# Optimization experiments

Hardware: AMD Instinct MI355X
Metric: run time of the kernel (lower is better)

Reference implementation:

```python
"""Hybrid streaming-encoder residual block (1 layer) with parallel gated token mixers.

Per layer:
  h = x + 1/2 * SwiGLU_1(RMSNorm(x))                         (macaron half-step FFN)
  n = RMSNorm(h)
  [zA | zB | gA | gB] = n @ W_in + b_in                      (single combined input projection)
  A: chunked spatial gating unit (gMLP): u, v = split(gelu(zA)); v = LN(v);
     per-head 128x128 chunk-causal position mixing s = (W_s * M) v + b_s; a = u * s
  B: multi-scale pooling (PoolFormer): 4 channel groups, trailing means over 2/4/8/16
     frames minus the frame itself, per-group linear map, per-channel scale
  y = sigmoid(gA) * (a @ W_brA) + sigmoid(gB) * (b @ W_brB)  (Griffin-style gated merge)
  h = h + y @ W_out
  h = h + 1/2 * SwiGLU_2(RMSNorm(h))
  out = RMSNorm(h)
Input x: (BATCH, SEQ, D_MODEL) float32. Output: (BATCH, SEQ, D_MODEL).
"""
import jax, jax.numpy as jnp
from jax import lax

D_MODEL = 2048
BATCH = 1
SEQ = 16384
DEPTH = 1

CHUNK = 64
SGU_BLOCK = 128
SGU_HEADS = 8
SGU_WIDTH = D_MODEL
SGU_HEAD_DIM = SGU_WIDTH // SGU_HEADS
POOL_WINDOWS = (2, 4, 8, 16)
POOL_GROUPS = len(POOL_WINDOWS)
POOL_WIDTH = D_MODEL
POOL_GROUP_DIM = POOL_WIDTH // POOL_GROUPS
N_BRANCHES = 2
D_FF = 5632
IN_COLS = 2 * SGU_WIDTH + POOL_WIDTH + N_BRANCHES * D_MODEL
RMS_EPS = 1e-6
LN_EPS = 1e-5


def _rmsnorm(x, g):
    xf = x.astype(jnp.float32)
    y = xf * lax.rsqrt(jnp.mean(xf * xf, axis=-1, keepdims=True) + RMS_EPS)
    return (y * g.astype(jnp.float32)).astype(x.dtype)


def _layernorm(x, g, b):
    xf = x.astype(jnp.float32)
    mu = jnp.mean(xf, axis=-1, keepdims=True)
    var = jnp.mean(jnp.square(xf - mu), axis=-1, keepdims=True)
    y = (xf - mu) * lax.rsqrt(var + LN_EPS)
    return (y * g.astype(jnp.float32) + b.astype(jnp.float32)).astype(x.dtype)


def _swiglu(x, w_in, w_out):
    gate, up = jnp.split(x @ w_in, 2, axis=-1)
    return (jax.nn.silu(gate) * up) @ w_out


def _spatial_gating(z, ln_g, ln_b, w_s, b_s):
    bsz, s_len, _ = z.shape
    u, v = jnp.split(jax.nn.gelu(z, approximate=False), 2, axis=-1)
    v = _layernorm(v, ln_g, ln_b)
    v = v.reshape(bsz, s_len // SGU_BLOCK, SGU_BLOCK, SGU_HEADS, SGU_HEAD_DIM)
    pos = jnp.arange(SGU_BLOCK)
    mask = (pos[None, :] // CHUNK) <= (pos[:, None] // CHUNK)
    w = w_s * mask.astype(w_s.dtype)[None]
    s = jnp.einsum('hij,bnjhd->bnihd', w, v) + b_s.T[:, :, None]
    return u * s.reshape(bsz, s_len, SGU_WIDTH)


def _multiscale_pool(p, pool_w, pool_scale):
    bsz, s_len, _ = p.shape
    pf = p.astype(jnp.float32)
    csum = jnp.concatenate([jnp.zeros((bsz, 1, POOL_WIDTH), jnp.float32),
                            jnp.cumsum(pf, axis=1)], axis=1)
    upper = csum[:, 1:]
    t = jnp.arange(s_len)
    outs = []
    for k, w in enumerate(POOL_WINDOWS):
        sl = slice(k * POOL_GROUP_DIM, (k + 1) * POOL_GROUP_DIM)
        lower = jnp.pad(csum[:, :s_len + 1 - w, sl], ((0, 0), (w - 1, 0), (0, 0)))
        cnt = jnp.minimum(t + 1, w).astype(jnp.float32)[None, :, None]
        outs.append((upper[..., sl] - lower) / cnt - pf[..., sl])
    pooled = jnp.stack(outs, axis=2).astype(p.dtype)
    mixed = jnp.einsum('bsgc,gcd->bsgd', pooled, pool_w)
    return mixed.reshape(bsz, s_len, POOL_WIDTH) * pool_scale


def setup_inputs(seed: int = 0) -> dict:
    key = jax.random.key(seed)
    ks = jax.random.split(key, 24)
    f32 = jnp.float32

    def nrm(k, shape, fan_in):
        return jax.random.normal(k, shape, f32) * (fan_in ** -0.5)

    def gain(k, shape):
        return 1.0 + 0.02 * jax.random.normal(k, shape, f32)

    return {
        "x": jax.random.normal(ks[0], (BATCH, SEQ, D_MODEL), f32),
        "ffn1_norm": gain(ks[1], (D_MODEL,)),
        "ffn1_w_in": nrm(ks[2], (D_MODEL, 2 * D_FF), D_MODEL),
        "ffn1_w_out": nrm(ks[3], (D_FF, D_MODEL), D_FF),
        "mix_norm": gain(ks[4], (D_MODEL,)),
        "w_in": nrm(ks[5], (D_MODEL, IN_COLS), D_MODEL),
        "b_in": 0.02 * jax.random.normal(ks[6], (IN_COLS,), f32),
        "sgu_ln_g": gain(ks[7], (SGU_WIDTH,)),
        "sgu_ln_b": 0.02 * jax.random.normal(ks[8], (SGU_WIDTH,), f32),
        "sgu_w_s": nrm(ks[9], (SGU_HEADS, SGU_BLOCK, SGU_BLOCK), SGU_BLOCK),
        "sgu_b_s": gain(ks[10], (SGU_HEADS, SGU_BLOCK)),
        "pool_w": nrm(ks[11], (POOL_GROUPS, POOL_GROUP_DIM, POOL_GROUP_DIM), POOL_GROUP_DIM),
        "pool_scale": gain(ks[12], (POOL_WIDTH,)),
        "w_branch_a": nrm(ks[13], (SGU_WIDTH, D_MODEL), SGU_WIDTH),
        "w_branch_b": nrm(ks[14], (POOL_WIDTH, D_MODEL), POOL_WIDTH),
        "w_out": nrm(ks[15], (D_MODEL, D_MODEL), D_MODEL),
        "ffn2_norm": gain(ks[16], (D_MODEL,)),
        "ffn2_w_in": nrm(ks[17], (D_MODEL, 2 * D_FF), D_MODEL),
        "ffn2_w_out": nrm(ks[18], (D_FF, D_MODEL), D_FF),
        "final_norm": gain(ks[19], (D_MODEL,)),
    }


def reference(x, ffn1_norm, ffn1_w_in, ffn1_w_out, mix_norm, w_in, b_in,
              sgu_ln_g, sgu_ln_b, sgu_w_s, sgu_b_s, pool_w, pool_scale,
              w_branch_a, w_branch_b, w_out, ffn2_norm, ffn2_w_in, ffn2_w_out,
              final_norm):
    h = x
    for _ in range(DEPTH):
        h = h + 0.5 * _swiglu(_rmsnorm(h, ffn1_norm), ffn1_w_in, ffn1_w_out)

        n = _rmsnorm(h, mix_norm)
        proj = n @ w_in + b_in
        o_a = 2 * SGU_WIDTH
        o_b = o_a + POOL_WIDTH
        z_a = proj[..., :o_a]
        z_b = proj[..., o_a:o_b]
        gate_a = jax.nn.sigmoid(proj[..., o_b:o_b + D_MODEL])
        gate_b = jax.nn.sigmoid(proj[..., o_b + D_MODEL:])

        y_a = _spatial_gating(z_a, sgu_ln_g, sgu_ln_b, sgu_w_s, sgu_b_s) @ w_branch_a
        y_b = _multiscale_pool(z_b, pool_w, pool_scale) @ w_branch_b
        merged = gate_a * y_a + gate_b * y_b
        h = h + merged @ w_out

        h = h + 0.5 * _swiglu(_rmsnorm(h, ffn2_norm), ffn2_w_in, ffn2_w_out)
    return _rmsnorm(h, final_norm).astype(x.dtype)
```

## Files before the change

kernel.hip:

```cpp
#include <hip/hip_runtime.h>
#include <hip/hip_cooperative_groups.h>
#include <cstdio>
#include <cstdint>
namespace cg = cooperative_groups;
namespace pg8 {
#define PG8_LAS __attribute__((address_space(3)))
typedef unsigned short bf16_t;
typedef short bf16x8 __attribute__((ext_vector_type(8)));
typedef float f32x4 __attribute__((ext_vector_type(4)));
typedef unsigned u32x4 __attribute__((ext_vector_type(4)));
constexpr int BM = 256, BK = 64, HALF = 128, HTB = HALF * BK * 2  , STAGE_BYTES = 8 * HTB, NXCD = 8, WGM = 8;

__host__ __device__ __forceinline__ int lds_byte(int r, int c) { const int st = (r >> 4) * 2 + (c >> 5), rr = r & 15, cc = c & 31, ob = rr * 64 + cc * 2; return st * 1024 + (ob ^ (((ob >> 9) & 1) << 5)); }
__host__ __device__ __forceinline__ void stage_rc(int b, int& R, int& C) { const int st = b / 1024, sb = b % 1024, swz = sb ^ (((sb >> 9) & 1) << 5); R = (st >> 1) * 16 + swz / 64; C = (st & 1) * 32 + (swz % 64) / 2; }
__host__ __device__ __forceinline__ int perm32(int rho) { const int n = rho >> 4, i = rho & 15; return 8 * (i >> 2) + 4 * n + (i & 3); }

struct Unit { int pm, pn; };
struct Gemm { const bf16_t* A; const bf16_t* Bt; int M, N, K, lda, ldb, gshift, gk; };

struct StaticOrder {
    int nM, nN, nwg, G, c;
    __host__ __device__ void init(int M, int N, int G_, int c_) { nM = M / BM; nN = N / BM; nwg = nM * nN; G = G_; c = c_; }
    __host__ __device__ bool next(int i, Unit& u) const {
        const long L = (long)i * G + c; if (L >= nwg) return false;
// ... 13 lines not shown
    f32x2 q = t * 0.5307027145f + (-0.7265760135f); q = q * t + 0.7107068705f; q = q * t + (-0.142248368f); q = q * t + 0.127414796f; q = q * t;
    const f32x2 s = (v * v) * (-0.72134752044f);
    f32x2 e; e.x = __builtin_amdgcn_exp2f(s.x); e.y = __builtin_amdgcn_exp2f(s.y);
    const f32x2 m = v * (q * e), r = v - m;
    f32x2 o; o.x = v.x < 0.f ? m.x : r.x; o.y = v.y < 0.f ? m.y : r.y; return o;
}

__device__ __forceinline__ float bf_lo(unsigned w) { return __uint_as_float(w << 16); }
__device__ __forceinline__ float bf_hi(unsigned w) { return __uint_as_float(w & 0xffff0000u); }
__device__ __forceinline__ float fast_sigmoid(float x) { return __builtin_amdgcn_rcpf(1.0f + __builtin_amdgcn_exp2f(x * -1.44269504089f)); }

__device__ __forceinline__ float row_rstd(const float* slots, int row, int fq) {
    const f32x4* sp = (const f32x4*)(slots + (size_t)row * 32 + fq * 8); const f32x4 a = sp[0], b = sp[1]; float q = ((a[0] + a[1]) + (a[2] + a[3])) + ((b[0] + b[1]) + (b[2] + b[3]));
    q += __shfl_xor(q, 16); q += __shfl_xor(q, 32); return 1.0f / sqrtf(q * (1.0f / 2048.0f) + 1e-6f);
}
__device__ __forceinline__ void row_rstd4(const float* slots, int row0, int fq, float (&rs)[4]) {
    f32x4 a[4], b[4];
#pragma unroll
    for (int m = 0; m < 4; ++m) { const f32x4* sp = (const f32x4*)(slots + (size_t)(row0 + 16 * m) * 32 + fq * 8); a[m] = sp[0]; b[m] = sp[1]; }
#pragma unroll
    for (int m = 0; m < 4; ++m) { float q = ((a[m][0] + a[m][1]) + (a[m][2] + a[m][3])) + ((b[m][0] + b[m][1]) + (b[m][2] + b[m][3]));
        q += __shfl_xor(q, 16); q += __shfl_xor(q, 32); rs[m] = 1.0f / sqrtf(q * (1.0f / 2048.0f) + 1e-6f); }
}
#define PG8_EPI_DRAIN() asm volatile("s_waitcnt vmcnt(0)" ::: "memory")
template <bool RS> struct EpiSwiglu {
    static constexpr bool PERM = true, AFTER_DRAIN = false;
    bf16_t* O; int ldc; const float* slots; const PG8_LAS float* rtab; int pm0;
    __device__ __forceinline__ void operator()(const f32x4 (&acc)[2][2][4][2], const Unit& u, int wr, int wc, int fr, int fq) const {
        const int row0 = u.pm * BM + wr * 64 + fr, col0 = u.pn * HALF + wc * 32 + 8 * fq;
#pragma unroll
        for (int ai = 0; ai < 2; ++ai) { float rs4[4] = {1.f, 1.f, 1.f, 1.f};
            if (RS) { if (u.pm == pm0) {
#pragma unroll
                for (int m = 0; m < 4; ++m) rs4[m] = rtab[wr * 64 + fr + ai * HALF + m * 16]; } else row_rstd4(slots, row0 + ai * HALF, fq, rs4); }
            u32x4 w[4];
#pragma unroll
            for (int m = 0; m < 4; ++m) {
                f32x4 g0 = acc[ai][0][m][0], g1 = acc[ai][0][m][1], u0 = acc[ai][1][m][0], u1 = acc[ai][1][m][1];
                if (RS) { const float rs = rs4[m]; g0 = g0 * rs; g1 = g1 * rs; u0 = u0 * rs; u1 = u1 * rs; }
#pragma unroll
                for (int j = 0; j < 4; ++j) { g0[j] = g0[j] * fast_sigmoid(g0[j]) * u0[j]; g1[j] = g1[j] * fast_sigmoid(g1[j]) * u1[j]; }
                w[m].x = cvt_pk_bf16(g0[0], g0[1]); w[m].y = cvt_pk_bf16(g0[2], g0[3]); w[m].z = cvt_pk_bf16(g1[0], g1[1]); w[m].w = cvt_pk_bf16(g1[2], g1[3]); }
            if (ai == 0) PG8_EPI_DRAIN();
#pragma unroll
            for (int m = 0; m < 4; ++m) *(u32x4*)(O + (size_t)(row0 + ai * HALF + m * 16) * ldc + col0) = w[m]; }
    }
};
template <bool NORM> struct EpiResid {
    static constexpr bool PERM = false, AFTER_DRAIN = false;
    const float* res; float* out; int ldc; float alpha; bf16_t* xn; float* slots;
    __device__ __forceinline__ void operator()(const f32x4 (&acc)[2][2][4][2], const Unit& u, int wr, int wc, int fr, int fq) const {
        const int row0 = u.pm * BM + wr * 64 + fr, col0 = u.pn * BM + wc * 32 + 4 * fq;
#pragma unroll
        for (int ai = 0; ai < 2; ++ai)
#pragma unroll
            for (int mp = 0; mp < 1; ++mp) { f32x4 r[4][2][2];
#pragma unroll
                for (int mm = 0; mm < 4; ++mm)
#pragma unroll
                    for (int bj = 0; bj < 2; ++bj)
#pragma unroll
                        for (int n = 0; n < 2; ++n) r[mm][bj][n] = *(const f32x4*)(res + (size_t)(row0 + ai * HALF + mm * 16) * ldc + col0 + bj * HALF + n * 16);
#pragma unroll
                for (int mm = 0; mm < 4; ++mm) { const int m = mm, row = row0 + ai * HALF + m * 16; const size_t off = (size_t)row * ldc + col0; float q = 0.f;
#pragma unroll
                    for (int bj = 0; bj < 2; ++bj)
#pragma unroll
                        for (int n = 0; n < 2; ++n) { const f32x4 o = r[mm][bj][n] + acc[ai][bj][m][n] * alpha; if (ai == 0 && mm == 0 && bj == 0 && n == 0) PG8_EPI_DRAIN(); *(f32x4*)(out + off + bj * HALF + n * 16) = o;
                            if (NORM) { q += (o[0] * o[0] + o[1] * o[1]) + (o[2] * o[2] + o[3] * o[3]); typedef unsigned u32x2 __attribute__((ext_vector_type(2)));
                                u32x2 w; w.x = cvt_pk_bf16(o[0], o[1]); w.y = cvt_pk_bf16(o[2], o[3]); *(u32x2*)(xn + off + bj * HALF + n * 16) = w; } }
                    if (NORM) { q += __shfl_xor(q, 16); q += __shfl_xor(q, 32); if (fq == 0) slots[(size_t)row * 32 + u.pn * 4 + wc] = q; } }
                asm volatile("" ::: "memory"); }
    }
};
struct EpiProj {
    static constexpr bool PERM = true, AFTER_DRAIN = false;
    bf16_t *U, *V, *ZB, *GA, *GB; const float* bias; float* stats; const float* slots; const PG8_LAS float* rtab; int pm0;
    __device__ __forceinline__ void operator()(const f32x4 (&acc)[2][2][4][2], const Unit& u, int wr, int wc, int fr, int fq) const {
        const int grp = u.pn >> 3, row0 = u.pm * BM + wr * 64 + fr, col0 = (u.pn & 7) * BM + wc * 32 + 8 * fq, bcol0 = u.pn * BM + wc * 32 + 8 * fq;
        bf16_t* base = grp == 0 ? U : grp == 1 ? V : grp == 2 ? ZB : grp == 3 ? GA : GB;
        f32x4 bv[2][2];
#pragma unroll
        for (int bj = 0; bj < 2; ++bj)
#pragma unroll
            for (int n = 0; n < 2; ++n) bv[bj][n] = *(const f32x4*)(bias + bcol0 + bj * HALF + 4 * n);
#pragma unroll
        for (int ai = 0; ai < 2; ++ai) { float rs4[4];
            if (u.pm == pm0) {
#pragma unroll
                for (int m = 0; m < 4; ++m) rs4[m] = rtab[wr * 64 + fr + ai * HALF + m * 16]; } else row_rstd4(slots, row0 + ai * HALF, fq, rs4);
#pragma unroll
            for (int m = 0; m < 4; ++m) { const int row = row0 + ai * HALF + m * 16; bf16_t* rowp = base + (size_t)row * 2048 + col0; float s = 0.f, q = 0.f; const float rs = rs4[m];
#pragma unroll
                for (int bj = 0; bj < 2; ++bj) { f32x4 v0 = acc[ai][bj][m][0] * rs + bv[bj][0], v1 = acc[ai][bj][m][1] * rs + bv[bj][1];
                    if (grp < 2) { f32x2 a = gelu_pk((f32x2){v0[0], v0[1]}), b = gelu_pk((f32x2){v0[2], v0[3]}), c = gelu_pk((f32x2){v1[0], v1[1]}), d = gelu_pk((f32x2){v1[2], v1[3]});
                        v0 = (f32x4){a.x, a.y, b.x, b.y}; v1 = (f32x4){c.x, c.y, d.x, d.y};
                        s += ((v0[0] + v0[1]) + (v0[2] + v0[3])) + ((v1[0] + v1[1]) + (v1[2] + v1[3]));
                        q += ((v0[0] * v0[0] + v0[1] * v0[1]) + (v0[2] * v0[2] + v0[3] * v0[3])) + ((v1[0] * v1[0] + v1[1] * v1[1]) + (v1[2] * v1[2] + v1[3] * v1[3])); }
                    else if (grp >= 3) {
#pragma unroll
                        for (int j = 0; j < 4; ++j) { v0[j] = fast_sigmoid(v0[j]); v1[j] = fast_sigmoid(v1[j]); } }
                    u32x4 w; w.x = cvt_pk_bf16(v0[0], v0[1]); w.y = cvt_pk_bf16(v0[2], v0[3]); w.z = cvt_pk_bf16(v1[0], v1[1]); w.w = cvt_pk_bf16(v1[2], v1[3]);
                    if (ai == 0 && m == 0 && bj == 0) PG8_EPI_DRAIN(); *(u32x4*)(rowp + bj * HALF) = w; }
                if (grp == 1) { s += __shfl_xor(s, 16); s += __shfl_xor(s, 32); q += __shfl_xor(q, 16); q += __shfl_xor(q, 32);
                    if (fq == 0) *(f32x2*)(stats + ((size_t)row * 32 + (u.pn & 7) * 4 + wc) * 2) = (f32x2){s, q}; } } }
    }
};
struct EpiScale {
    static constexpr bool PERM = true, AFTER_DRAIN = false;
    bf16_t* O; const float* scale;
    __device__ __forceinline__ void operator()(const f32x4 (&acc)[2][2][4][2], const Unit& u, int wr, int wc, int fr, int fq) const {
        const int row0 = u.pm * BM + wr * 64 + fr, col0 = u.pn * BM + wc * 32 + 8 * fq;
        f32x4 sv[2][2];
#pragma unroll
        for (int bj = 0; bj < 2; ++bj)
#pragma unroll
            for (int n = 0; n < 2; ++n) sv[bj][n] = *(const f32x4*)(scale + col0 + bj * HALF + 4 * n);
#pragma unroll
        for (int ai = 0; ai < 2; ++ai)
#pragma unroll
            for (int m = 0; m < 4; ++m) { bf16_t* rowp = O + (size_t)(row0 + ai * HALF + m * 16) * 2048 + col0;
#pragma unroll
                for (int bj = 0; bj < 2; ++bj) { const f32x4 v0 = acc[ai][bj][m][0] * sv[bj][0], v1 = acc[ai][bj][m][1] * sv[bj][1];
                    u32x4 w; w.x = cvt_pk_bf16(v0[0], v0[1]); w.y = cvt_pk_bf16(v0[2], v0[3]); w.z = cvt_pk_bf16(v1[0], v1[1]); w.w = cvt_pk_bf16(v1[2], v1[3]);
                    if (ai == 0 && m == 0 && bj == 0) PG8_EPI_DRAIN(); *(u32x4*)(rowp + bj * HALF) = w; } }
    }
};
template <bool ADD> struct EpiGate {
    static constexpr bool PERM = true, AFTER_DRAIN = false;
    const bf16_t* G; const bf16_t* P; bf16_t* O;
    __device__ __forceinline__ void operator()(const f32x4 (&acc)[2][2][4][2], const Unit& u, int wr, int wc, int fr, int fq) const {
        const int row0 = u.pm * BM + wr * 64 + fr, col0 = u.pn * BM + wc * 32 + 8 * fq;
#pragma unroll
        for (int ai = 0; ai < 2; ++ai)
#pragma unroll
            for (int mp = 0; mp < 1; ++mp) { u32x4 gw[4][2], pw[4][2];
#pragma unroll
                for (int mm = 0; mm < 4; ++mm)
#pragma unroll
                    for (int bj = 0; bj < 2; ++bj) { const size_t off = (size_t)(row0 + ai * HALF + mm * 16) * 2048 + col0 + bj * HALF; gw[mm][bj] = *(const u32x4*)(G + off); if (ADD) pw[mm][bj] = *(const u32x4*)(P + off); }
#pragma unroll
                for (int mm = 0; mm < 4; ++mm)
#pragma unroll
                    for (int bj = 0; bj < 2; ++bj) { const int m = mm; const size_t off = (size_t)(row0 + ai * HALF + m * 16) * 2048 + col0 + bj * HALF; const u32x4 g4 = gw[mm][bj]; f32x4 v0 = acc[ai][bj][m][0], v1 = acc[ai][bj][m][1];
                        v0 = v0 * (f32x4){bf_lo(g4.x), bf_hi(g4.x), bf_lo(g4.y), bf_hi(g4.y)}; v1 = v1 * (f32x4){bf_lo(g4.z), bf_hi(g4.z), bf_lo(g4.w), bf_hi(g4.w)};
                        if (ADD) { const u32x4 p4 = pw[mm][bj];
                            v0 = v0 + (f32x4){bf_lo(p4.x), bf_hi(p4.x), bf_lo(p4.y), bf_hi(p4.y)}; v1 = v1 + (f32x4){bf_lo(p4.z), bf_hi(p4.z), bf_lo(p4.w), bf_hi(p4.w)}; }
                        u32x4 w; w.x = cvt_pk_bf16(v0[0], v0[1]); w.y = cvt_pk_bf16(v0[2], v0[3]); w.z = cvt_pk_bf16(v1[0], v1[1]); w.w = cvt_pk_bf16(v1[2], v1[3]);
                        if (ai == 0 && mm == 0 && bj == 0) PG8_EPI_DRAIN(); *(u32x4*)(O + off) = w; }
                asm volatile("" ::: "memory"); }
    }
};

template <class Epi, class Sched, bool ALIGN_EPI = false, bool SP2 = false>
__device__ __forceinline__ void gemm_phase(PG8_LAS unsigned char* lds, const Gemm g, const Sched& S, const Epi& E, const int wid) {
    int lane0 = (int)__builtin_amdgcn_mbcnt_hi(~0u, __builtin_amdgcn_mbcnt_lo(~0u, 0u)); asm volatile("" : "+v"(lane0));
    const int lane = lane0, tid = wid * 64 + lane, wr = wid >> 2, wc = wid & 3, fr = lane & 15, fq = lane >> 4;
    const int K = g.K, nt = K / BK;
    unsigned voffA[2], voffB[2];
#pragma unroll
    for (int i = 0; i < 2; ++i) { int R, C; stage_rc(tid * 16 + i * 8192, R, C); const int Rb = Epi::PERM ? ((R & ~31) + perm32(R & 31)) : R;
        voffA[i] = (unsigned)(R * g.lda + C) * 2u; voffB[i] = (unsigned)(Rb * g.ldb + C) * 2u; }
    const size_t kstep = (size_t)(BK * 2);
    const size_t hstepA = (size_t)HALF * g.lda * 2, hstepB = (size_t)HALF * g.ldb * 2;
    const size_t tstepA = 2 * hstepA, tstepB = 2 * hstepB;
    const unsigned ldsw = (unsigned)wid * 1024u;
    const int aoff = lds_byte(wr * 64 + fr, fq * 8), boff = lds_byte(wc * 32 + fr, fq * 8);
#define PG8_SA(b, h) (((b) * 2 + (h)) * HTB)
#define PG8_SB(b, h) ((4 + (b) * 2 + (h)) * HTB)
#define PG8_STAGE(bufoff, gbase, voff) do { _Pragma("unroll") for (int _i = 0; _i < 2; ++_i) \
        __builtin_amdgcn_global_load_lds((const unsigned*)((const char*)(gbase) + (voff)[_i]), (PG8_LAS unsigned*)(lds + (bufoff) + ldsw + _i * 8192), 16, 0, 0); } while (0)
#define PG8_LDA(dst, b, h) do { _Pragma("unroll") for (int m = 0; m < 4; ++m) _Pragma("unroll") for (int k = 0; k < 2; ++k) dst[m][k] = *(const PG8_LAS bf16x8*)(lds + PG8_SA(b, h) + aoff + m * 2048 + k * 1024); } while (0)
#define PG8_LDB(dst, b, h) do { _Pragma("unroll") for (int n = 0; n < 2; ++n) _Pragma("unroll") for (int k = 0; k < 2; ++k) dst[n][k] = *(const PG8_LAS bf16x8*)(lds + PG8_SB(b, h) + boff + n * 2048 + k * 1024); } while (0)
#define PG8_MMA(ai, bj, At, Bt) do { __builtin_amdgcn_s_setprio(1); _Pragma("unroll") for (int k = 0; k < 2; ++k) _Pragma("unroll") for (int m = 0; m < 4; ++m) _Pragma("unroll") for (int nn = 0; nn < 2; ++nn) { const int n = (m & 1) ? 1 - nn : nn;     \
        acc[ai][bj][m][n] = __builtin_amdgcn_mfma_f32_16x16x32_bf16(Bt[n][k], At[m][k], acc[ai][bj][m][n], 0, 0, 0); } __builtin_amdgcn_s_setprio(0); } while (0)
#define PG8_WAIT_V8_UNLESS(c) asm volatile("s_cmp_lg_u32 %0, 0\n\ts_cbranch_scc1 1\n\ts_waitcnt vmcnt(8)" :: "s"(__builtin_amdgcn_readfirstlane((unsigned)(c))) : "memory", "scc")
#define PG8_WAIT_V(n) asm volatile("s_waitcnt vmcnt(" #n ")" ::: "memory")
#define PG8_WAIT_L(n) asm volatile("s_waitcnt lgkmcnt(" #n ")" ::: "memory")
#define PG8_BAR __builtin_amdgcn_s_barrier()
#define PG8_SCHED __builtin_amdgcn_sched_barrier(0)
    Unit cur, nxt; int ui = 0;
    if (!S.next(0, cur)) return;
    f32x4 acc[2][2][4][2];
#pragma unroll
    for (int a = 0; a < 2; ++a)
#pragma unroll
        for (int b = 0; b < 2; ++b)
#pragma unroll
            for (int m = 0; m < 4; ++m)
#pragma unroll
                for (int n = 0; n < 2; ++n) acc[a][b][m][n] = (f32x4){0.f, 0.f, 0.f, 0.f};
    bf16x8 At[4][2], B0[2][2], B1[2][2];
    const char* cA = (const char*)g.A + (size_t)cur.pm * tstepA + (size_t)((cur.pn >> g.gshift) * g.gk) * 2; const char* cB = (const char*)g.Bt + (size_t)cur.pn * tstepB;
    S.a_ready(cur);
    if constexpr (SP2) {
        PG8_STAGE(PG8_SB(0, 0), cB, voffB); PG8_STAGE(PG8_SB(0, 1), cB + hstepB, voffB); PG8_STAGE(PG8_SA(0, 0), cA, voffA); PG8_STAGE(PG8_SA(0, 1), cA + hstepA, voffA);
        if (wr == 1) PG8_BAR;
        PG8_WAIT_V(2); PG8_BAR;
        PG8_STAGE(PG8_SB(1, 0), cB + kstep, voffB); PG8_STAGE(PG8_SA(1, 0), cA + kstep, voffA); PG8_STAGE(PG8_SB(1, 1), cB + hstepB + kstep, voffB);
        PG8_WAIT_V(6); PG8_BAR;
    } else {
        PG8_STAGE(PG8_SB(0, 0), cB, voffB); PG8_STAGE(PG8_SA(0, 0), cA, voffA); PG8_STAGE(PG8_SB(0, 1), cB + hstepB, voffB); PG8_STAGE(PG8_SA(0, 1), cA + hstepA, voffA);
        if (wr == 1) PG8_BAR;
        PG8_WAIT_V(4); PG8_BAR;
        PG8_STAGE(PG8_SB(1, 0), cB + kstep, voffB); PG8_STAGE(PG8_SA(1, 0), cA + kstep, voffA); PG8_STAGE(PG8_SB(1, 1), cB + hstepB + kstep, voffB);
        PG8_WAIT_V(6); PG8_BAR;
    }
    for (;;) {
        const bool has_next = S.next(ui + 1, nxt);
        const char* nA = has_next ? (const char*)g.A + (size_t)nxt.pm * tstepA + (size_t)((nxt.pn >> g.gshift) * g.gk) * 2 : cA; const char* nB = has_next ? (const char*)g.Bt + (size_t)nxt.pn * tstepB : cB;
        for (int t = 0; t < nt; t += 2) {
            const bool last = (t == nt - 2);
            const char* a1 = cA + (size_t)(t + 1) * kstep;
            const char* a2 = last ? nA : cA + (size_t)(t + 2) * kstep; const char* b2 = last ? nB : cB + (size_t)(t + 2) * kstep;
            const char* a3 = a2 + kstep; const char* b3 = b2 + kstep;
            if (last && has_next) S.a_ready(nxt);
            if constexpr (SP2) {
            const bool fresh = (t == 0) && (ui > 0);
            PG8_LDB(B0, 0, 0); PG8_LDB(B1, 0, 1); PG8_SCHED; PG8_LDA(At, 0, 0); PG8_STAGE(PG8_SA(1, 1), a1 + hstepA, voffA);
            PG8_WAIT_V8_UNLESS(fresh); PG8_WAIT_L(0); PG8_BAR; PG8_MMA(0, 0, At, B0); PG8_MMA(0, 1, At, B1); PG8_BAR; PG8_SCHED;
            PG8_LDA(At, 0, 1); PG8_STAGE(PG8_SB(0, 0), b2, voffB); PG8_STAGE(PG8_SB(0, 1), b2 + hstepB, voffB); PG8_STAGE(PG8_SA(0, 0), a2, voffA);
            PG8_WAIT_V8_UNLESS(fresh); PG8_WAIT_L(0); PG8_BAR; PG8_MMA(1, 0, At, B0); PG8_MMA(1, 1, At, B1); PG8_BAR; PG8_SCHED;
            PG8_LDB(B0, 1, 0); PG8_LDB(B1, 1, 1); PG8_SCHED; PG8_LDA(At, 1, 0); PG8_STAGE(PG8_SA(0, 1), a2 + hstepA, voffA);
            PG8_WAIT_V(8); PG8_WAIT_L(0); PG8_BAR; PG8_MMA(0, 0, At, B0); PG8_MMA(0, 1, At, B1); PG8_BAR; PG8_SCHED;
            PG8_LDA(At, 1, 1); PG8_STAGE(PG8_SB(1, 0), b3, voffB); PG8_STAGE(PG8_SB(1, 1), b3 + hstepB, voffB); PG8_STAGE(PG8_SA(1, 0), a3, voffA);
            PG8_WAIT_V(8); PG8_WAIT_L(0); PG8_BAR; PG8_MMA(1, 0, At, B0); PG8_MMA(1, 1, At, B1); PG8_BAR; PG8_SCHED;
            } else {
            PG8_LDB(B0, 0, 0); PG8_SCHED; PG8_LDA(At, 0, 0); PG8_STAGE(PG8_SA(1, 1), a1 + hstepA, voffA);
            PG8_WAIT_L(8); PG8_BAR; PG8_WAIT_L(0); PG8_MMA(0, 0, At, B0); PG8_BAR; PG8_SCHED;
            PG8_LDB(B1, 0, 1); PG8_STAGE(PG8_SB(0, 0), b2, voffB);
            PG8_BAR; PG8_WAIT_L(0); PG8_MMA(0, 1, At, B1); PG8_BAR;
            PG8_LDA(At, 0, 1); PG8_STAGE(PG8_SA(0, 0), a2, voffA);
            PG8_BAR; PG8_WAIT_L(0); PG8_MMA(1, 0, At, B0); PG8_BAR; PG8_SCHED;
            PG8_STAGE(PG8_SB(0, 1), b2 + hstepB, voffB);
            PG8_WAIT_V(6); PG8_BAR; PG8_MMA(1, 1, At, B1); PG8_BAR;
            PG8_LDB(B0, 1, 0); PG8_SCHED; PG8_LDA(At, 1, 0); PG8_STAGE(PG8_SA(0, 1), a2 + hstepA, voffA);
            PG8_WAIT_L(8); PG8_BAR; PG8_WAIT_L(0); PG8_MMA(0, 0, At, B0); PG8_BAR; PG8_SCHED;
            PG8_LDB(B1, 1, 1); PG8_STAGE(PG8_SB(1, 0), b3, voffB);
            PG8_BAR; PG8_WAIT_L(0); PG8_MMA(0, 1, At, B1); PG8_BAR;
            PG8_LDA(At, 1, 1); PG8_STAGE(PG8_SA(1, 0), a3, voffA);
            PG8_BAR; PG8_WAIT_L(0); PG8_MMA(1, 0, At, B0); PG8_BAR; PG8_SCHED;
            PG8_STAGE(PG8_SB(1, 1), b3 + hstepB, voffB);
            PG8_WAIT_V(6); PG8_BAR; PG8_MMA(1, 1, At, B1); PG8_BAR;
            }
        }
// ... 179 lines not shown
}
__device__ __forceinline__ void bf8_to_f(const v4u z, f32x4& a, f32x4& b) { a = (f32x4){pg8::bf_lo(z.x), pg8::bf_hi(z.x), pg8::bf_lo(z.y), pg8::bf_hi(z.y)}; b = (f32x4){pg8::bf_lo(z.z), pg8::bf_hi(z.z), pg8::bf_lo(z.w), pg8::bf_hi(z.w)}; }
__device__ __forceinline__ void pool_phase(const bf16* __restrict__ ZB, bf16* __restrict__ PO, int gtid, int gthreads) {
    for (int item = gtid; item < 512 * 256; item += gthreads) {
        const int c8 = item & 255, seg = item >> 8, w = 2 << (c8 >> 6), t0 = seg * 32; const bf16* zp = ZB + c8 * 8;
        f32x4 s0 = (f32x4){0.f, 0.f, 0.f, 0.f}, s1 = s0;
        { v4u z[16];
#pragma unroll
            for (int k = 0; k < 16; ++k) { const int t = t0 - 1 - k; z[k] = (k < w && t >= 0) ? *(const v4u*)(zp + (size_t)t * 2048) : (v4u){0u, 0u, 0u, 0u}; }
#pragma unroll
            for (int k = 0; k < 16; ++k) { f32x4 a, b; bf8_to_f(z[k], a, b); s0 += a; s1 += b; } }
#pragma unroll 1
        for (int blk = 0; blk < 4; ++blk) { v4u zc[8], zo[8];
#pragma unroll
            for (int k = 0; k < 8; ++k) { const int t = t0 + 8 * blk + k; zc[k] = *(const v4u*)(zp + (size_t)t * 2048); zo[k] = (t >= w) ? *(const v4u*)(zp + (size_t)(t - w) * 2048) : (v4u){0u, 0u, 0u, 0u}; }
#pragma unroll
            for (int k = 0; k < 8; ++k) { const int t = t0 + 8 * blk + k; f32x4 c0, c1, o0, o1; bf8_to_f(zc[k], c0, c1); bf8_to_f(zo[k], o0, o1);
                s0 += c0 - o0; s1 += c1 - o1;
                const float inv = 1.0f / (float)(t + 1 < w ? t + 1 : w); const f32x4 p0 = s0 * inv - c0, p1 = s1 * inv - c1;
                v4u o; o.x = pk2(p0.x, p0.y); o.y = pk2(p0.z, p0.w); o.z = pk2(p1.x, p1.y); o.w = pk2(p1.z, p1.w); *(v4u*)(PO + (size_t)t * 2048 + c8 * 8) = o; } }
    }
}

#define XB_TMO      128
#define XB_XCNT(j)  (256  + 64 * (j))
#define XB_XSUB(j)  (1280 + 64 * (j))
#define XB_XGEN(j)  (2304 + 64 * (j))
#define XB_TOP      3328
#define XB_TOPGEN   3392
#define XCD_BAR_WORDS 3456
#define XB_SPIN_CAP (1u << 18)

__device__ __forceinline__ unsigned xb_ld(unsigned* p)              { return __hip_atomic_load(p, __ATOMIC_RELAXED, __HIP_MEMORY_SCOPE_AGENT); }
__device__ __forceinline__ unsigned xb_add(unsigned* p, unsigned v) { return __hip_atomic_fetch_add(p, v, __ATOMIC_RELAXED, __HIP_MEMORY_SCOPE_AGENT); }
__device__ __forceinline__ unsigned xb_xcc_id() { return (unsigned)__builtin_amdgcn_s_getreg((3 << 11) | 20) & 0xFu; }
#define XB_SPIN(cond, bar) do { unsigned _sp = 0; while (cond) { __builtin_amdgcn_s_sleep(1); \
    if ((++_sp & 255u) == 0u) { if (xb_ld(&(bar)[XB_TMO])) break; if (_sp > XB_SPIN_CAP) { atomicAdd(&(bar)[XB_TMO], 1u); break; } } } } while (0)

struct XcdBarrier {
    unsigned* bar; unsigned x;
    volatile LAS unsigned* st;
};

__device__ __forceinline__ XcdBarrier xcd_barrier_post(unsigned* bar, volatile LAS unsigned* st) {
    XcdBarrier b; b.bar = bar; b.x = xb_xcc_id(); b.st = st;
    if (threadIdx.x == 0) (void)xb_add(&bar[XB_XCNT(b.x)], 1u);
// ... 78 lines not shown
            if (r < IT_FFN_IN) { t = t_swiglu(args.in[2], W1i_t, r, nullptr); break; } r -= IT_FFN_IN; \
            if (r < IT_FFN_OUT) { t = t_plain(args.in[3], FF, D, W1o_t, r, nullptr); break; } r -= IT_FFN_OUT; \
            if (r < IT_FFN_IN) { t = t_swiglu(args.in[17], W2i_t, r, args.in[16]); break; } r -= IT_FFN_IN; \
            if (r < IT_FFN_OUT) { t = t_plain(args.in[18], FF, D, W2o_t, r, nullptr); break; } r -= IT_FFN_OUT; \
            if (r < IT_WIN) { t = t_plain(args.in[5], D, NIN, Win_t, r, args.in[4]); break; } r -= IT_WIN; \
            if (r < IT_DD) { t = t_plain(args.in[13], D, D, Wba_t, r, nullptr); break; } r -= IT_DD; \
            if (r < IT_DD) { t = t_plain(args.in[14], D, D, Wbb_t, r, nullptr); break; } r -= IT_DD; \
            if (r < IT_DD) { t = t_plain(args.in[15], D, D, Wout_t, r, nullptr); break; } r -= IT_DD; \
            { const int gp = r / IT_POOL; t = t_plain(args.in[11] + (size_t)gp * 512 * 512, 512, 512, Wpool_t + (size_t)gp * 512 * 512, r % IT_POOL, nullptr); } } while (0)
        if (gw < NIT) { TItem cur, nx; f32x4 rc[8], rn[8]; P0_ITEM(cur, gw); t_load(cur, rc, lane); nx = cur;
            if (gw + NGW < NIT) { P0_ITEM(nx, gw + NGW); t_load(nx, rn, lane); }
            for (int it = gw; it < NIT; it += NGW) { const int nit = it + 2 * NGW; TItem n2 = nx; f32x4 r2[8];
                if (nit < NIT) { P0_ITEM(n2, nit); t_load(n2, r2, lane); }
                t_store(cur, rc, scr, lane); cur = nx; nx = n2;
#pragma unroll
                for (int i = 0; i < 8; ++i) { rc[i] = rn[i]; rn[i] = r2[i]; } } }
#undef P0_ITEM
        rms_rows<false>(x, args.in[1], XN, gw, NGW, lane);
    }
    SEAM(0);
    if (IN(1)) { PTRS(); pg8::Gemm g{XN, W1i_t, M, 2 * FF, D, D, D, 0, 0}; pg8::StaticOrder S; S.init(M, 2 * FF, G, bid); pg8::EpiSwiglu<false> E{HID, FF, nullptr, nullptr, -1};
        pg8::gemm_phase<pg8::EpiSwiglu<false>, pg8::StaticOrder, true, true>(lds, g, S, E, wave); }
    SEAM(1);
    if (IN(2)) { PTRS(); pg8::Gemm g{HID, W1o_t, M, D, FF, FF, FF, 0, 0}; pg8::StaticOrder S; S.init(M, D, G, bid); pg8::EpiResid<true> E{x, out, D, 0.5f, XN, SLOTS};
        pg8::gemm_phase<pg8::EpiResid<true>, pg8::StaticOrder, true, true>(lds, g, S, E, wave); }
    SEAM(2);
    if (IN(3)) { PTRS(); pg8::Gemm g{XN, Win_t, M, NIN, D, D, D, 0, 0}; pg8::StaticOrder S; S.init(M, NIN, G, bid); pg8::Unit u0{0, 0}; S.next(0, u0); build_rstd_table(lds, SLOTS, u0.pm, wave * 64 + LANE());
        pg8::EpiProj E{U, V, ZB, GA, GB, args.in[6], STATS, SLOTS, (const LAS float*)(lds + RSTD_OFF), u0.pm};
        pg8::gemm_phase<pg8::EpiProj, pg8::StaticOrder, true, true>(lds, g, S, E, wave); }
    SEAM(3);
    if (IN(4)) { PTRS();
#ifndef NO_SGU
        sgu_phase(lds, U, V, STATS, args.in[7], args.in[8], args.in[9], args.in[10], G, bid, wave);
#endif
#ifndef NO_POOL
        pool_phase(ZB, XN, (bid * NWAVES + wave) * 64 + LANE(), G * NWAVES * 64);
#endif
    }
    SEAM(4);
    if (IN(5)) { PTRS();
        { pg8::Gemm g{XN, Wpool_t, M, D, 512, D, 512, 1, 512}; pg8::StaticOrder S; S.init(M, D, G, bid); pg8::EpiScale E{V, args.in[12]};
          pg8::gemm_phase<pg8::EpiScale, pg8::StaticOrder, true, true>(lds, g, S, E, wave); }
        { pg8::Gemm g{U, Wba_t, M, D, D, D, D, 0, 0}; pg8::StaticOrder S; S.init(M, D, G, bid); pg8::EpiGate<false> E{GA, GA, GA};
          pg8::gemm_phase<pg8::EpiGate<false>, pg8::StaticOrder, true, true>(lds, g, S, E, wave); }
    }
    SEAM(5);
    if (IN(6)) { PTRS(); pg8::Gemm g{V, Wbb_t, M, D, D, D, D, 0, 0}; pg8::StaticOrder S; S.init(M, D, G, bid); pg8::EpiGate<true> E{GB, GA, GB};
        pg8::gemm_phase<pg8::EpiGate<true>, pg8::StaticOrder, true, true>(lds, g, S, E, wave); }
    SEAM(6);
    if (IN(7)) { PTRS(); pg8::Gemm g{GB, Wout_t, M, D, D, D, D, 0, 0}; pg8::StaticOrder S; S.init(M, D, G, bid); pg8::EpiResid<true> E{out, out, D, 1.0f, XN, SLOTS};
        pg8::gemm_phase<pg8::EpiResid<true>, pg8::StaticOrder, true, true>(lds, g, S, E, wave); }
    SEAM(7);
    if (IN(8)) { PTRS(); pg8::Gemm g{XN, W2i_t, M, 2 * FF, D, D, D, 0, 0}; pg8::StaticOrder S; S.init(M, 2 * FF, G, bid); pg8::Unit u0{0, 0}; S.next(0, u0); build_rstd_table(lds, SLOTS, u0.pm, wave * 64 + LANE());
        pg8::EpiSwiglu<true> E{HID, FF, SLOTS, (const LAS float*)(lds + RSTD_OFF), u0.pm};
        pg8::gemm_phase<pg8::EpiSwiglu<true>, pg8::StaticOrder, true, true>(lds, g, S, E, wave); }
    SEAM(8);
    if (IN(9)) { PTRS(); pg8::Gemm g{HID, W2o_t, M, D, FF, FF, FF, 0, 0}; pg8::StaticOrder S; S.init(M, D, G, bid); pg8::EpiResid<false> E{out, out, D, 0.5f, nullptr, nullptr};
        pg8::gemm_phase<pg8::EpiResid<false>, pg8::StaticOrder, true, true>(lds, g, S, E, wave); }
    SEAM(9);
    if (IN(10)) { PTRS(); const int lane = LANE(); rms_rows<true>(out, args.in[19], out, gw, NGW, lane); }
#undef IN
#undef SEAM
}

extern "C" void kernel_launch(void* const* d_in, const int* in_sizes, int n_in, void* d_out, int out_size, void* d_ws, size_t ws_size, hipStream_t stream) {
    static int grid = 0;
    if (grid == 0) {
        if (n_in != 20 || in_sizes[0] != M * D || out_size != M * D || ws_size < WS_END) { fprintf(stderr, "kernel_launch: unexpected shapes (n_in %d, in0 %d, out %d, ws %zu, need %zu); nothing launched\n", n_in, n_in > 0 ? in_sizes[0] : -1, out_size, ws_size, (size_t)WS_END); grid = -1; return; }
        int dev = 0, cus = 0, per_cu = 0;
        (void)hipGetDevice(&dev); (void)hipDeviceGetAttribute(&cus, hipDeviceAttributeMultiprocessorCount, dev);
        if (hipFuncSetAttribute((const void*)mk_fwd, hipFuncAttributeMaxDynamicSharedMemorySize, LDS_BYTES) != hipSuccess) { fprintf(stderr, "kernel_launch: hipFuncSetAttribute failed\n"); grid = -1; return; }
        if (hipOccupancyMaxActiveBlocksPerMultiprocessor(&per_cu, (const void*)mk_fwd, NWAVES * 64, LDS_BYTES) != hipSuccess || per_cu < 1) { fprintf(stderr, "kernel_launch: occupancy query says %d\n", per_cu); per_cu = 1; }
        (void)hipGetLastError();
        grid = cus * per_cu;
        if (grid % 8 != 0 || grid <= 0) { fprintf(stderr, "kernel_launch: grid %d not a multiple of 8\n", grid); grid = -1; return; }
    }
    if (grid < 0) return;
    if (hipMemsetAsync((char*)d_ws + WS_BAR, 0, BAR_BYTES, stream) != hipSuccess) { fprintf(stderr, "kernel_launch: memset of the barrier words failed\n"); return; }
    Args a{};
    for (int i = 0; i < 20; ++i) a.in[i] = (const float*)d_in[i];
    a.out = (float*)d_out; a.ws = (unsigned char*)d_ws;
#if MK_PER_PHASE
    for (int p = 0; p < N_PHASES; ++p) { a.ph_lo = p; a.ph_hi = p + 1; hipLaunchKernelGGL(mk_fwd, dim3(grid), dim3(NWAVES * 64), LDS_BYTES, stream, a); }
// ... 8 lines not shown
```

Baseline: 3.293 ms.

## Keep residual stream in bf16 workspace and fold final RMSNorm stats into epilogues

The fp32 residual stream written to out after each residual GEMM is replaced by a bf16 copy in XN with per-row sum-of-squares slots, via a new EpiResidB epilogue. The final RMSNorm then reads the bf16 rows plus the precomputed slots instead of recomputing over fp32 data, and the pool intermediate moves into the output buffer. The explicit vmcnt drains in epilogues and the conditional wait on fresh tiles are removed. This cuts fp32 read/write traffic for the residual path, but accumulates the residual in bf16, which loses precision across layers.

```diff
diff --git a/kernel.hip b/kernel.hip
--- a/kernel.hip
+++ b/kernel.hip
@@ -59,7 +59,6 @@
     for (int m = 0; m < 4; ++m) { float q = ((a[m][0] + a[m][1]) + (a[m][2] + a[m][3])) + ((b[m][0] + b[m][1]) + (b[m][2] + b[m][3]));
         q += __shfl_xor(q, 16); q += __shfl_xor(q, 32); rs[m] = 1.0f / sqrtf(q * (1.0f / 2048.0f) + 1e-6f); }
 }
-#define PG8_EPI_DRAIN() asm volatile("s_waitcnt vmcnt(0)" ::: "memory")
 template <bool RS> struct EpiSwiglu {
     static constexpr bool PERM = true, AFTER_DRAIN = false;
     bf16_t* O; int ldc; const float* slots; const PG8_LAS float* rtab; int pm0;
@@ -70,17 +69,14 @@
             if (RS) { if (u.pm == pm0) {
 #pragma unroll
                 for (int m = 0; m < 4; ++m) rs4[m] = rtab[wr * 64 + fr + ai * HALF + m * 16]; } else row_rstd4(slots, row0 + ai * HALF, fq, rs4); }
-            u32x4 w[4];
-#pragma unroll
-            for (int m = 0; m < 4; ++m) {
+#pragma unroll
+            for (int m = 0; m < 4; ++m) { bf16_t* rowp = O + (size_t)(row0 + ai * HALF + m * 16) * ldc + col0;
                 f32x4 g0 = acc[ai][0][m][0], g1 = acc[ai][0][m][1], u0 = acc[ai][1][m][0], u1 = acc[ai][1][m][1];
                 if (RS) { const float rs = rs4[m]; g0 = g0 * rs; g1 = g1 * rs; u0 = u0 * rs; u1 = u1 * rs; }
 #pragma unroll
                 for (int j = 0; j < 4; ++j) { g0[j] = g0[j] * fast_sigmoid(g0[j]) * u0[j]; g1[j] = g1[j] * fast_sigmoid(g1[j]) * u1[j]; }
-                w[m].x = cvt_pk_bf16(g0[0], g0[1]); w[m].y = cvt_pk_bf16(g0[2], g0[3]); w[m].z = cvt_pk_bf16(g1[0], g1[1]); w[m].w = cvt_pk_bf16(g1[2], g1[3]); }
-            if (ai == 0) PG8_EPI_DRAIN();
-#pragma unroll
-            for (int m = 0; m < 4; ++m) *(u32x4*)(O + (size_t)(row0 + ai * HALF + m * 16) * ldc + col0) = w[m]; }
+                u32x4 w; w.x = cvt_pk_bf16(g0[0], g0[1]); w.y = cvt_pk_bf16(g0[2], g0[3]); w.z = cvt_pk_bf16(g1[0], g1[1]); w.w = cvt_pk_bf16(g1[2], g1[3]);
+                *(u32x4*)rowp = w; } }
     }
 };
 template <bool NORM> struct EpiResid {
@@ -103,11 +99,36 @@
 #pragma unroll
                     for (int bj = 0; bj < 2; ++bj)
 #pragma unroll
-                        for (int n = 0; n < 2; ++n) { const f32x4 o = r[mm][bj][n] + acc[ai][bj][m][n] * alpha; if (ai == 0 && mm == 0 && bj == 0 && n == 0) PG8_EPI_DRAIN(); *(f32x4*)(out + off + bj * HALF + n * 16) = o;
+                        for (int n = 0; n < 2; ++n) { const f32x4 o = r[mm][bj][n] + acc[ai][bj][m][n] * alpha; *(f32x4*)(out + off + bj * HALF + n * 16) = o;
                             if (NORM) { q += (o[0] * o[0] + o[1] * o[1]) + (o[2] * o[2] + o[3] * o[3]); typedef unsigned u32x2 __attribute__((ext_vector_type(2)));
                                 u32x2 w; w.x = cvt_pk_bf16(o[0], o[1]); w.y = cvt_pk_bf16(o[2], o[3]); *(u32x2*)(xn + off + bj * HALF + n * 16) = w; } }
                     if (NORM) { q += __shfl_xor(q, 16); q += __shfl_xor(q, 32); if (fq == 0) slots[(size_t)row * 32 + u.pn * 4 + wc] = q; } }
                 asm volatile("" ::: "memory"); }
+    }
+};
+template <bool RES_BF16> struct EpiResidB {
+    static constexpr bool PERM = true, AFTER_DRAIN = false;
+    const float* res; bf16_t* xn; float* slots; float alpha;
+    __device__ __forceinline__ void operator()(const f32x4 (&acc)[2][2][4][2], const Unit& u, int wr, int wc, int fr, int fq) const {
+        const int row0 = u.pm * BM + wr * 64 + fr, col0 = u.pn * BM + wc * 32 + 8 * fq;
+#pragma unroll
+        for (int ai = 0; ai < 2; ++ai) { u32x4 rb[4][2]; f32x4 rf[4][2][2];
+#pragma unroll
+            for (int m = 0; m < 4; ++m)
+#pragma unroll
+                for (int bj = 0; bj < 2; ++bj) { const size_t off = (size_t)(row0 + ai * HALF + m * 16) * 2048 + col0 + bj * HALF;
+                    if (RES_BF16) rb[m][bj] = *(const u32x4*)(xn + off); else { rf[m][bj][0] = *(const f32x4*)(res + off); rf[m][bj][1] = *(const f32x4*)(res + off + 4); } }
+#pragma unroll
+            for (int m = 0; m < 4; ++m) { const int row = row0 + ai * HALF + m * 16; float q = 0.f;
+#pragma unroll
+                for (int bj = 0; bj < 2; ++bj) { const size_t off = (size_t)row * 2048 + col0 + bj * HALF; f32x4 r0, r1;
+                    if (RES_BF16) { const u32x4 b = rb[m][bj]; r0 = (f32x4){bf_lo(b.x), bf_hi(b.x), bf_lo(b.y), bf_hi(b.y)}; r1 = (f32x4){bf_lo(b.z), bf_hi(b.z), bf_lo(b.w), bf_hi(b.w)}; } else { r0 = rf[m][bj][0]; r1 = rf[m][bj][1]; }
+                    const f32x4 o0 = r0 + acc[ai][bj][m][0] * alpha, o1 = r1 + acc[ai][bj][m][1] * alpha;
+                    q += ((o0[0] * o0[0] + o0[1] * o0[1]) + (o0[2] * o0[2] + o0[3] * o0[3])) + ((o1[0] * o1[0] + o1[1] * o1[1]) + (o1[2] * o1[2] + o1[3] * o1[3]));
+                    u32x4 w; w.x = cvt_pk_bf16(o0[0], o0[1]); w.y = cvt_pk_bf16(o0[2], o0[3]); w.z = cvt_pk_bf16(o1[0], o1[1]); w.w = cvt_pk_bf16(o1[2], o1[3]);
+                    *(u32x4*)(xn + off) = w; }
+                q += __shfl_xor(q, 16); q += __shfl_xor(q, 32); if (fq == 0) slots[(size_t)row * 32 + u.pn * 4 + wc] = q; }
+            asm volatile("" ::: "memory"); }
     }
 };
 struct EpiProj {
@@ -138,7 +159,7 @@
 #pragma unroll
                         for (int j = 0; j < 4; ++j) { v0[j] = fast_sigmoid(v0[j]); v1[j] = fast_sigmoid(v1[j]); } }
                     u32x4 w; w.x = cvt_pk_bf16(v0[0], v0[1]); w.y = cvt_pk_bf16(v0[2], v0[3]); w.z = cvt_pk_bf16(v1[0], v1[1]); w.w = cvt_pk_bf16(v1[2], v1[3]);
-                    if (ai == 0 && m == 0 && bj == 0) PG8_EPI_DRAIN(); *(u32x4*)(rowp + bj * HALF) = w; }
+                    *(u32x4*)(rowp + bj * HALF) = w; }
                 if (grp == 1) { s += __shfl_xor(s, 16); s += __shfl_xor(s, 32); q += __shfl_xor(q, 16); q += __shfl_xor(q, 32);
                     if (fq == 0) *(f32x2*)(stats + ((size_t)row * 32 + (u.pn & 7) * 4 + wc) * 2) = (f32x2){s, q}; } } }
     }
@@ -160,7 +181,7 @@
 #pragma unroll
                 for (int bj = 0; bj < 2; ++bj) { const f32x4 v0 = acc[ai][bj][m][0] * sv[bj][0], v1 = acc[ai][bj][m][1] * sv[bj][1];
                     u32x4 w; w.x = cvt_pk_bf16(v0[0], v0[1]); w.y = cvt_pk_bf16(v0[2], v0[3]); w.z = cvt_pk_bf16(v1[0], v1[1]); w.w = cvt_pk_bf16(v1[2], v1[3]);
-                    if (ai == 0 && m == 0 && bj == 0) PG8_EPI_DRAIN(); *(u32x4*)(rowp + bj * HALF) = w; } }
+                    *(u32x4*)(rowp + bj * HALF) = w; } }
     }
 };
 template <bool ADD> struct EpiGate {
@@ -184,7 +205,7 @@
                         if (ADD) { const u32x4 p4 = pw[mm][bj];
                             v0 = v0 + (f32x4){bf_lo(p4.x), bf_hi(p4.x), bf_lo(p4.y), bf_hi(p4.y)}; v1 = v1 + (f32x4){bf_lo(p4.z), bf_hi(p4.z), bf_lo(p4.w), bf_hi(p4.w)}; }
                         u32x4 w; w.x = cvt_pk_bf16(v0[0], v0[1]); w.y = cvt_pk_bf16(v0[2], v0[3]); w.z = cvt_pk_bf16(v1[0], v1[1]); w.w = cvt_pk_bf16(v1[2], v1[3]);
-                        if (ai == 0 && mm == 0 && bj == 0) PG8_EPI_DRAIN(); *(u32x4*)(O + off) = w; }
+                        *(u32x4*)(O + off) = w; }
                 asm volatile("" ::: "memory"); }
     }
 };
@@ -211,7 +232,6 @@
 #define PG8_LDB(dst, b, h) do { _Pragma("unroll") for (int n = 0; n < 2; ++n) _Pragma("unroll") for (int k = 0; k < 2; ++k) dst[n][k] = *(const PG8_LAS bf16x8*)(lds + PG8_SB(b, h) + boff + n * 2048 + k * 1024); } while (0)
 #define PG8_MMA(ai, bj, At, Bt) do { __builtin_amdgcn_s_setprio(1); _Pragma("unroll") for (int k = 0; k < 2; ++k) _Pragma("unroll") for (int m = 0; m < 4; ++m) _Pragma("unroll") for (int nn = 0; nn < 2; ++nn) { const int n = (m & 1) ? 1 - nn : nn;     \
         acc[ai][bj][m][n] = __builtin_amdgcn_mfma_f32_16x16x32_bf16(Bt[n][k], At[m][k], acc[ai][bj][m][n], 0, 0, 0); } __builtin_amdgcn_s_setprio(0); } while (0)
-#define PG8_WAIT_V8_UNLESS(c) asm volatile("s_cmp_lg_u32 %0, 0\n\ts_cbranch_scc1 1\n\ts_waitcnt vmcnt(8)" :: "s"(__builtin_amdgcn_readfirstlane((unsigned)(c))) : "memory", "scc")
 #define PG8_WAIT_V(n) asm volatile("s_waitcnt vmcnt(" #n ")" ::: "memory")
 #define PG8_WAIT_L(n) asm volatile("s_waitcnt lgkmcnt(" #n ")" ::: "memory")
 #define PG8_BAR __builtin_amdgcn_s_barrier()
@@ -253,11 +273,10 @@
             const char* a3 = a2 + kstep; const char* b3 = b2 + kstep;
             if (last && has_next) S.a_ready(nxt);
             if constexpr (SP2) {
-            const bool fresh = (t == 0) && (ui > 0);
             PG8_LDB(B0, 0, 0); PG8_LDB(B1, 0, 1); PG8_SCHED; PG8_LDA(At, 0, 0); PG8_STAGE(PG8_SA(1, 1), a1 + hstepA, voffA);
-            PG8_WAIT_V8_UNLESS(fresh); PG8_WAIT_L(0); PG8_BAR; PG8_MMA(0, 0, At, B0); PG8_MMA(0, 1, At, B1); PG8_BAR; PG8_SCHED;
+            PG8_WAIT_V(8); PG8_WAIT_L(0); PG8_BAR; PG8_MMA(0, 0, At, B0); PG8_MMA(0, 1, At, B1); PG8_BAR; PG8_SCHED;
             PG8_LDA(At, 0, 1); PG8_STAGE(PG8_SB(0, 0), b2, voffB); PG8_STAGE(PG8_SB(0, 1), b2 + hstepB, voffB); PG8_STAGE(PG8_SA(0, 0), a2, voffA);
-            PG8_WAIT_V8_UNLESS(fresh); PG8_WAIT_L(0); PG8_BAR; PG8_MMA(1, 0, At, B0); PG8_MMA(1, 1, At, B1); PG8_BAR; PG8_SCHED;
+            PG8_WAIT_V(8); PG8_WAIT_L(0); PG8_BAR; PG8_MMA(1, 0, At, B0); PG8_MMA(1, 1, At, B1); PG8_BAR; PG8_SCHED;
             PG8_LDB(B0, 1, 0); PG8_LDB(B1, 1, 1); PG8_SCHED; PG8_LDA(At, 1, 0); PG8_STAGE(PG8_SA(0, 1), a2 + hstepA, voffA);
             PG8_WAIT_V(8); PG8_WAIT_L(0); PG8_BAR; PG8_MMA(0, 0, At, B0); PG8_MMA(0, 1, At, B1); PG8_BAR; PG8_SCHED;
             PG8_LDA(At, 1, 1); PG8_STAGE(PG8_SB(1, 0), b3, voffB); PG8_STAGE(PG8_SB(1, 1), b3 + hstepB, voffB); PG8_STAGE(PG8_SA(1, 0), a3, voffA);
@@ -483,6 +502,26 @@
     }
 }
 
+__device__ __forceinline__ void final_rows(const bf16* xn, const float* slots, const float* gain, float* out, int gw, int NGW, int lane) {
+    if (gw >= M) return;
+    v4u v[4], nv[4]; float sq, nsq = 0.f;
+#pragma unroll
+    for (int j = 0; j < 4; ++j) v[j] = __builtin_nontemporal_load((const v4u*)(xn + (size_t)gw * D) + lane + 64 * j);
+    sq = slots[(size_t)gw * 32 + (lane & 31)];
+    for (int m = gw; m < M; m += NGW) {
+        if (m + NGW < M) {
+#pragma unroll
+            for (int j = 0; j < 4; ++j) nv[j] = __builtin_nontemporal_load((const v4u*)(xn + (size_t)(m + NGW) * D) + lane + 64 * j);
+            nsq = slots[(size_t)(m + NGW) * 32 + (lane & 31)]; }
+        const float rstd = 1.0f / sqrtf(wave_sum(sq) * (0.5f / D) + RMS_EPS);
+#pragma unroll
+        for (int j = 0; j < 4; ++j) { const int c = (lane + 64 * j) * 8; f32x4 a, b; bf8_to_f(v[j], a, b); const f32x4 g0 = *(const f32x4*)(gain + c), g1 = *(const f32x4*)(gain + c + 4);
+            f32x4* o = (f32x4*)(out + (size_t)m * D + c); o[0] = a * rstd * g0; o[1] = b * rstd * g1; }
+#pragma unroll
+        for (int j = 0; j < 4; ++j) v[j] = nv[j];
+        sq = nsq;
+    }
+}
 #define XB_TMO      128
 #define XB_XCNT(j)  (256  + 64 * (j))
 #define XB_XSUB(j)  (1280 + 64 * (j))
@@ -607,8 +646,8 @@
     if (IN(1)) { PTRS(); pg8::Gemm g{XN, W1i_t, M, 2 * FF, D, D, D, 0, 0}; pg8::StaticOrder S; S.init(M, 2 * FF, G, bid); pg8::EpiSwiglu<false> E{HID, FF, nullptr, nullptr, -1};
         pg8::gemm_phase<pg8::EpiSwiglu<false>, pg8::StaticOrder, true, true>(lds, g, S, E, wave); }
     SEAM(1);
-    if (IN(2)) { PTRS(); pg8::Gemm g{HID, W1o_t, M, D, FF, FF, FF, 0, 0}; pg8::StaticOrder S; S.init(M, D, G, bid); pg8::EpiResid<true> E{x, out, D, 0.5f, XN, SLOTS};
-        pg8::gemm_phase<pg8::EpiResid<true>, pg8::StaticOrder, true, true>(lds, g, S, E, wave); }
+    if (IN(2)) { PTRS(); pg8::Gemm g{HID, W1o_t, M, D, FF, FF, FF, 0, 0}; pg8::StaticOrder S; S.init(M, D, G, bid); pg8::EpiResidB<false> E{x, XN, SLOTS, 0.5f};
+        pg8::gemm_phase<pg8::EpiResidB<false>, pg8::StaticOrder, true, true>(lds, g, S, E, wave); }
     SEAM(2);
     if (IN(3)) { PTRS(); pg8::Gemm g{XN, Win_t, M, NIN, D, D, D, 0, 0}; pg8::StaticOrder S; S.init(M, NIN, G, bid); pg8::Unit u0{0, 0}; S.next(0, u0); build_rstd_table(lds, SLOTS, u0.pm, wave * 64 + LANE());
         pg8::EpiProj E{U, V, ZB, GA, GB, args.in[6], STATS, SLOTS, (const LAS float*)(lds + RSTD_OFF), u0.pm};
@@ -619,12 +658,12 @@
         sgu_phase(lds, U, V, STATS, args.in[7], args.in[8], args.in[9], args.in[10], G, bid, wave);
 #endif
 #ifndef NO_POOL
-        pool_phase(ZB, XN, (bid * NWAVES + wave) * 64 + LANE(), G * NWAVES * 64);
+        pool_phase(ZB, (bf16*)out, (bid * NWAVES + wave) * 64 + LANE(), G * NWAVES * 64);
 #endif
     }
     SEAM(4);
     if (IN(5)) { PTRS();
-        { pg8::Gemm g{XN, Wpool_t, M, D, 512, D, 512, 1, 512}; pg8::StaticOrder S; S.init(M, D, G, bid); pg8::EpiScale E{V, args.in[12]};
+        { pg8::Gemm g{(const bf16*)out, Wpool_t, M, D, 512, D, 512, 1, 512}; pg8::StaticOrder S; S.init(M, D, G, bid); pg8::EpiScale E{V, args.in[12]};
           pg8::gemm_phase<pg8::EpiScale, pg8::StaticOrder, true, true>(lds, g, S, E, wave); }
         { pg8::Gemm g{U, Wba_t, M, D, D, D, D, 0, 0}; pg8::StaticOrder S; S.init(M, D, G, bid); pg8::EpiGate<false> E{GA, GA, GA};
           pg8::gemm_phase<pg8::EpiGate<false>, pg8::StaticOrder, true, true>(lds, g, S, E, wave); }
@@ -633,17 +672,17 @@
     if (IN(6)) { PTRS(); pg8::Gemm g{V, Wbb_t, M, D, D, D, D, 0, 0}; pg8::StaticOrder S; S.init(M, D, G, bid); pg8::EpiGate<true> E{GB, GA, GB};
         pg8::gemm_phase<pg8::EpiGate<true>, pg8::StaticOrder, true, true>(lds, g, S, E, wave); }
     SEAM(6);
-    if (IN(7)) { PTRS(); pg8::Gemm g{GB, Wout_t, M, D, D, D, D, 0, 0}; pg8::StaticOrder S; S.init(M, D, G, bid); pg8::EpiResid<true> E{out, out, D, 1.0f, XN, SLOTS};
-        pg8::gemm_phase<pg8::EpiResid<true>, pg8::StaticOrder, true, true>(lds, g, S, E, wave); }
+    if (IN(7)) { PTRS(); pg8::Gemm g{GB, Wout_t, M, D, D, D, D, 0, 0}; pg8::StaticOrder S; S.init(M, D, G, bid); pg8::EpiResidB<true> E{nullptr, XN, SLOTS, 1.0f};
+        pg8::gemm_phase<pg8::EpiResidB<true>, pg8::StaticOrder, true, true>(lds, g, S, E, wave); }
     SEAM(7);
     if (IN(8)) { PTRS(); pg8::Gemm g{XN, W2i_t, M, 2 * FF, D, D, D, 0, 0}; pg8::StaticOrder S; S.init(M, 2 * FF, G, bid); pg8::Unit u0{0, 0}; S.next(0, u0); build_rstd_table(lds, SLOTS, u0.pm, wave * 64 + LANE());
         pg8::EpiSwiglu<true> E{HID, FF, SLOTS, (const LAS float*)(lds + RSTD_OFF), u0.pm};
         pg8::gemm_phase<pg8::EpiSwiglu<true>, pg8::StaticOrder, true, true>(lds, g, S, E, wave); }
     SEAM(8);
-    if (IN(9)) { PTRS(); pg8::Gemm g{HID, W2o_t, M, D, FF, FF, FF, 0, 0}; pg8::StaticOrder S; S.init(M, D, G, bid); pg8::EpiResid<false> E{out, out, D, 0.5f, nullptr, nullptr};
-        pg8::gemm_phase<pg8::EpiResid<false>, pg8::StaticOrder, true, true>(lds, g, S, E, wave); }
+    if (IN(9)) { PTRS(); pg8::Gemm g{HID, W2o_t, M, D, FF, FF, FF, 0, 0}; pg8::StaticOrder S; S.init(M, D, G, bid); pg8::EpiResidB<true> E{nullptr, XN, SLOTS, 0.5f};
+        pg8::gemm_phase<pg8::EpiResidB<true>, pg8::StaticOrder, true, true>(lds, g, S, E, wave); }
     SEAM(9);
-    if (IN(10)) { PTRS(); const int lane = LANE(); rms_rows<true>(out, args.in[19], out, gw, NGW, lane); }
+    if (IN(10)) { PTRS(); const int lane = LANE(); final_rows(XN, SLOTS, args.in[19], out, gw, NGW, lane); }
 #undef IN
 #undef SEAM
 }
```

Result: faster. 3.174 ms (median of 2 runs) (-3.6%).
